# Kernel tuning notes

Hardware: AMD Instinct MI355X
Metric: run time of the kernel (lower is better)

The kernel has to match this reference:

```python
"""Hybrid bidirectional encoder trunk: 4 interleaved layers (multi-scale pooling mixer / 2-D neighbourhood attention), each followed by a squared-ReLU MLP, pre-RMSNorm, plain residuals, final RMSNorm.
The same parameter arrays are applied to two request groups.
Inputs:  x_prompt (BATCH, SEQ, D_MODEL), x_sample (DEC_BATCH, DEC_SEQ, D_MODEL), weights.
Outputs: (y_prompt (BATCH, SEQ, D_MODEL), y_sample (DEC_BATCH, DEC_SEQ, D_MODEL)).
"""
import jax, jax.numpy as jnp
from jax import lax
import numpy as np

D_MODEL = 1024
BATCH = 32
SEQ = 2048
DEPTH = 4
DEC_BATCH = 16
DEC_SEQ = 4096

GRID_W = 64
N_MIXERS = 2
POOL_WINDOWS = (2, 4, 8, 16)
N_POOL_GROUPS = 4
POOL_GROUP = D_MODEL // N_POOL_GROUPS
N_HEADS = 16
HEAD_DIM = D_MODEL // N_HEADS
WIN_ROWS = 8
WIN_COLS = 16
Q_BLOCK_COLS = 16
K_BLOCK_COLS = Q_BLOCK_COLS + WIN_COLS
N_COL_BLOCKS = GRID_W // Q_BLOCK_COLS
D_FF = 4 * D_MODEL
RMS_EPS = 1e-6
NEG_INF = -1e30
N_POOL_LAYERS = (DEPTH + 1) // 2
N_ATTN_LAYERS = DEPTH // 2


def rms_norm(x, g):
    xf = x.astype(jnp.float32)
    y = xf * lax.rsqrt(jnp.mean(xf * xf, axis=-1, keepdims=True) + RMS_EPS)
    return (y * g.astype(jnp.float32)).astype(x.dtype)


def pool_mixer(h, w_groups, scale):
    b, s, _ = h.shape
    hg = h.reshape(b, s, N_POOL_GROUPS, POOL_GROUP).astype(jnp.float32)
    cs = jnp.concatenate([jnp.zeros((b, 1, N_POOL_GROUPS, POOL_GROUP), jnp.float32),
                          jnp.cumsum(hg, axis=1)], axis=1)
    t = jnp.arange(s)[:, None]
    w = jnp.array(POOL_WINDOWS, dtype=jnp.int32)[None, :]
    lo = jnp.clip(t - w // 2, 0, s - 1)
    hi = jnp.clip(t + w // 2 - 1, 0, s - 1)
    g_idx = jnp.arange(N_POOL_GROUPS)[None, :]
    window_sum = cs[:, hi + 1, g_idx, :] - cs[:, lo, g_idx, :]
    count = (hi - lo + 1).astype(jnp.float32)[None, :, :, None]
    pooled = (window_sum / count - hg).astype(h.dtype)
    mixed = jnp.einsum('bsgc,gcd->bsgd', pooled, w_groups)
    return mixed.reshape(b, s, D_MODEL) * scale


def _column_structure():
    qc = np.arange(GRID_W).reshape(N_COL_BLOCKS, Q_BLOCK_COLS)
    kb_start = np.clip(np.arange(N_COL_BLOCKS) * Q_BLOCK_COLS - WIN_COLS // 2, 0, GRID_W - K_BLOCK_COLS)
    kc = kb_start[:, None] + np.arange(K_BLOCK_COLS)[None, :]
    win_start = np.clip(qc - WIN_COLS // 2, 0, GRID_W - WIN_COLS)
    col_valid = (kc[:, None, :] >= win_start[:, :, None]) & (kc[:, None, :] < win_start[:, :, None] + WIN_COLS)
    dc_idx = np.clip(kc[:, None, :] - qc[:, :, None] + WIN_COLS - 1, 0, 2 * WIN_COLS - 2)
    return kc, col_valid, dc_idx


def neighborhood_attention(h, w_qkv, w_o, rpb):
    b, s, _ = h.shape
    rows = s // GRID_W
    kr = min(WIN_ROWS, rows)
    qkv = h @ w_qkv
    q, k, v = jnp.split(qkv, 3, axis=-1)
    q = q.reshape(b, rows, GRID_W, N_HEADS, HEAD_DIM) * (HEAD_DIM ** -0.5)
    k = k.reshape(b, rows, GRID_W, N_HEADS, HEAD_DIM)
    v = v.reshape(b, rows, GRID_W, N_HEADS, HEAD_DIM)
    kc_np, col_valid_np, dc_idx_np = _column_structure()
    kc = jnp.asarray(kc_np)
    col_valid = jnp.asarray(col_valid_np)[:, :, None, :]
    dc_idx = jnp.asarray(dc_idx_np)[:, :, None, :]

    def row_block(args):
        r, q_row = args
        r0 = jnp.clip(r - kr // 2, 0, rows - kr)
        k_rows = lax.dynamic_slice_in_dim(k, r0, kr, axis=1)
        v_rows = lax.dynamic_slice_in_dim(v, r0, kr, axis=1)
        k_blk = k_rows[:, :, kc]
        v_blk = v_rows[:, :, kc]
        qb = q_row.reshape(b, N_COL_BLOCKS, Q_BLOCK_COLS, N_HEADS, HEAD_DIM)
        sc = jnp.einsum('bjqhd,brjchd->bhjqrc', qb, k_blk,
                        preferred_element_type=jnp.float32)
        dr_idx = (r0 + jnp.arange(kr) - r + WIN_ROWS - 1)[None, None, :, None]
        bias = rpb[:, dr_idx, dc_idx]
        sc = jnp.where(col_valid, sc + bias[None].astype(jnp.float32), NEG_INF)
        p = jax.nn.softmax(sc, axis=(-2, -1)).astype(v.dtype)
        o = jnp.einsum('bhjqrc,brjchd->bjqhd', p, v_blk)
        return o.reshape(b, GRID_W, D_MODEL)

    out = lax.map(row_block, (jnp.arange(rows), jnp.moveaxis(q, 1, 0)))
    out = jnp.moveaxis(out, 0, 1).reshape(b, s, D_MODEL)
    return out @ w_o


def trunk(x, norm_mix, pool_w, pool_scale, w_qkv, rpb, w_o, norm_mlp, w_up, w_down, norm_final):
    for i in range(DEPTH):
        h = rms_norm(x, norm_mix[i])
        j = i // N_MIXERS
        if i % N_MIXERS == 0:
            x = x + pool_mixer(h, pool_w[j], pool_scale[j])
        else:
            x = x + neighborhood_attention(h, w_qkv[j], w_o[j], rpb[j])
        h = rms_norm(x, norm_mlp[i])
        x = x + jnp.square(jax.nn.relu(h @ w_up[i])) @ w_down[i]
    return rms_norm(x, norm_final)


def setup_inputs(seed: int = 0) -> dict:
    key = jax.random.key(seed)
    ks = jax.random.split(key, 12)
    f32 = jnp.float32
    return {
        "x_prompt": jax.random.normal(ks[0], (BATCH, SEQ, D_MODEL), f32),
        "x_sample": jax.random.normal(ks[1], (DEC_BATCH, DEC_SEQ, D_MODEL), f32),
        "norm_mix": 1.0 + 0.02 * jax.random.normal(ks[2], (DEPTH, D_MODEL), f32),
        "pool_w": jax.random.normal(ks[3], (N_POOL_LAYERS, N_POOL_GROUPS, POOL_GROUP, POOL_GROUP), f32) * POOL_GROUP ** -0.5,
        "pool_scale": 1.0 + 0.02 * jax.random.normal(ks[4], (N_POOL_LAYERS, D_MODEL), f32),
        "w_qkv": jax.random.normal(ks[5], (N_ATTN_LAYERS, D_MODEL, 3 * D_MODEL), f32) * D_MODEL ** -0.5,
        "rpb": 0.1 * jax.random.normal(ks[6], (N_ATTN_LAYERS, N_HEADS, 2 * WIN_ROWS - 1, 2 * WIN_COLS - 1), f32),
        "w_o": jax.random.normal(ks[7], (N_ATTN_LAYERS, D_MODEL, D_MODEL), f32) * D_MODEL ** -0.5,
        "norm_mlp": 1.0 + 0.02 * jax.random.normal(ks[8], (DEPTH, D_MODEL), f32),
        "w_up": jax.random.normal(ks[9], (DEPTH, D_MODEL, D_FF), f32) * D_MODEL ** -0.5,
        "w_down": jax.random.normal(ks[10], (DEPTH, D_FF, D_MODEL), f32) * D_FF ** -0.5,
        "norm_final": 1.0 + 0.02 * jax.random.normal(ks[11], (D_MODEL,), f32),
    }


def reference(x_prompt, x_sample, norm_mix, pool_w, pool_scale, w_qkv, rpb, w_o, norm_mlp, w_up, w_down, norm_final):
    y_prompt = trunk(x_prompt, norm_mix, pool_w, pool_scale, w_qkv, rpb, w_o, norm_mlp, w_up, w_down, norm_final)
    y_sample = trunk(x_sample, norm_mix, pool_w, pool_scale, w_qkv, rpb, w_o, norm_mlp, w_up, w_down, norm_final)
    return (y_prompt, y_sample)
```

## Files before the change

kernel.hip:

```cpp
#include <hip/hip_runtime.h>
#include <hip/hip_cooperative_groups.h>
#include <cstdio>
#include <cstdint>
namespace cg = cooperative_groups;
namespace pg8 {
#define PG8_LAS __attribute__((address_space(3)))
typedef unsigned short bf16_t;
typedef short bf16x8 __attribute__((ext_vector_type(8)));
typedef float f32x4 __attribute__((ext_vector_type(4)));
typedef unsigned u32x4 __attribute__((ext_vector_type(4)));
constexpr int BM = 256, BK = 64, HALF = 128, HTB = HALF * BK * 2  , STAGE_BYTES = 8 * HTB, NXCD = 8, WGM = 8;

__host__ __device__ __forceinline__ int lds_byte(int r, int c) { const int st = (r >> 4) * 2 + (c >> 5), rr = r & 15, cc = c & 31, ob = rr * 64 + cc * 2; return st * 1024 + (ob ^ (((ob >> 9) & 1) << 5)); }
__host__ __device__ __forceinline__ void stage_rc(int b, int& R, int& C) { const int st = b / 1024, sb = b % 1024, swz = sb ^ (((sb >> 9) & 1) << 5); R = (st >> 1) * 16 + swz / 64; C = (st & 1) * 32 + (swz % 64) / 2; }
__host__ __device__ __forceinline__ int perm32(int rho) { const int n = rho >> 4, i = rho & 15; return 8 * (i >> 2) + 4 * n + (i & 3); }

struct Unit { int pm, pn; };
struct Gemm { const bf16_t* A; const bf16_t* Bt; int M, N, K; size_t a_pn_stride; int a_tiled; };

struct StaticOrder {
    int nM, nN, nwg, G, c;
    __host__ __device__ void init(int M, int N, int G_, int c_) { nM = M / BM; nN = N / BM; nwg = nM * nN; G = G_; c = c_; }
    __host__ __device__ bool next(int i, Unit& u) const {
        const long L = (long)i * G + c; if (L >= nwg) return false;
// ... 207 lines not shown
#undef PG8_BAR
#undef PG8_SCHED
}
}
#ifndef PG8_SP2
#define PG8_SP2 true
#endif
#ifndef PG8_ALIGN
#define PG8_ALIGN true
#endif

constexpr int NWAVES = 8;
constexpr int D = 1024, FF = 4096, NH = 16, HD = 64, DEPTH = 4;
constexpr int NTOK = 131072;
constexpr int GROUP_TOK = 65536;
#ifndef MK_CH
#define MK_CH 65536
#endif
constexpr int CH = MK_CH;
constexpr int NCHUNK = NTOK / CH;
constexpr float RMS_EPS = 1e-6f;
constexpr float LOG2E = 1.4426950408889634f;
static_assert(GROUP_TOK % CH == 0 && CH % 4096 == 0, "chunking");

constexpr size_t MiB = 1u << 20;
constexpr size_t WS_WPOOL = 2 * MiB;
constexpr size_t WS_WQKV = 4 * MiB;
constexpr size_t WS_WO = 16 * MiB;
constexpr size_t WS_WUP = 20 * MiB;
constexpr size_t WS_WDN = 52 * MiB;
constexpr size_t WS_XN = 96 * MiB;
constexpr size_t WS_PG = WS_XN + (size_t)CH * D * 2;
constexpr size_t WS_ACT = WS_PG + (size_t)CH * D * 2;
constexpr size_t WS_CTL = 0, CTL_ZERO_BYTES = 65536;
constexpr size_t WS_STAT = 86 * MiB;
static_assert(WS_STAT + 2 * (size_t)CH * 64 <= WS_XN, "stat arrays");
constexpr size_t WS_END = WS_ACT + (size_t)CH * FF * 2;
static_assert(WS_XN >= WS_WDN + 32 * MiB && WS_END <= 1024 * MiB, "d_ws map");

constexpr int RING_BYTES = 131072;
constexpr int BIAS_OFF = RING_BYTES;
constexpr int MISC_OFF = RING_BYTES + 4096;
constexpr int LDS_BYTES = 147456;

#define GAS __attribute__((address_space(1)))
#define LAS __attribute__((address_space(3)))
typedef unsigned short bf16;
typedef unsigned v4u __attribute__((ext_vector_type(4)));
typedef unsigned v2u __attribute__((ext_vector_type(2)));
typedef float f32x4 __attribute__((ext_vector_type(4)));
typedef short bf16x8 __attribute__((ext_vector_type(8)));
typedef short s16x4 __attribute__((ext_vector_type(4)));
#define LDS_WAIT() asm volatile("s_waitcnt lgkmcnt(0)" ::: "memory")
typedef float f32x2_t __attribute__((ext_vector_type(2))); typedef __bf16 bf16x2_t __attribute__((ext_vector_type(2)));
__device__ __forceinline__ unsigned pk2(float lo, float hi) { f32x2_t v = {lo, hi}; bf16x2_t b = __builtin_convertvector(v, bf16x2_t); return __builtin_bit_cast(unsigned, b); }
__device__ __forceinline__ float wave_sum(float v) {
#pragma unroll
    for (int o = 1; o < 64; o <<= 1) v += __shfl_xor(v, o);
    return v;
}

__device__ __forceinline__ void transpose_item(const float* W, int K, int N, bf16* WT, int row_off, const float* nscale, const float* kscale, LAS float* scr, int item, int lane) {
    const int nblk = N / 32, kb = item / nblk, nb = item % nblk, k0 = 64 * kb, n0 = 32 * nb;
    float wv[32];
#pragma unroll
    for (int i = 0; i < 32; ++i) wv[i] = W[(size_t)(k0 + 2 * i + (lane >> 5)) * N + n0 + (lane & 31)];
#pragma unroll
    for (int i = 0; i < 32; ++i) scr[(2 * i + (lane >> 5)) * 33 + (lane & 31)] = wv[i];
    LDS_WAIT(); asm volatile("" ::: "memory");
    const int c = lane & 7;
    float ks[8];
#pragma unroll
    for (int e = 0; e < 8; ++e) ks[e] = kscale ? kscale[k0 + 8 * c + e] : 1.f;
#pragma unroll
    for (int j = 0; j < 4; ++j) { const int n = (lane >> 3) + 8 * j; const LAS float* s = scr + (8 * c) * 33 + n;
        const float sc = nscale ? nscale[n0 + n] : 1.f;
        v4u o; o.x = pk2(s[0 * 33] * sc * ks[0], s[1 * 33] * sc * ks[1]); o.y = pk2(s[2 * 33] * sc * ks[2], s[3 * 33] * sc * ks[3]); o.z = pk2(s[4 * 33] * sc * ks[4], s[5 * 33] * sc * ks[5]); o.w = pk2(s[6 * 33] * sc * ks[6], s[7 * 33] * sc * ks[7]);
        { const int ng = row_off + n0 + n, nr = ng & 127, cc = nr & 31, slot = (((cc >> 2) & 1) << 4) | ((cc >> 3) << 2) | (cc & 3), kk = k0 + 8 * c;
          *(GAS v4u*)((GAS char*)WT + ((size_t)(((ng >> 8) * 2 + ((ng >> 7) & 1)) * (K >> 6) + (kk >> 6)) << 14) + pg8::lds_byte((nr & ~31) + slot, kk & 63)) = o; } }
    LDS_WAIT(); asm volatile("" ::: "memory");
}

struct Ptrs {
    const float *x_in[2], *norm_mix, *pool_w, *pool_scale, *w_qkv, *rpb, *w_o, *norm_mlp, *w_up, *w_down, *norm_final;
    float* out; unsigned char* ws;
};

__device__ __forceinline__ void prologue(const Ptrs& P, LAS unsigned char* lds, int gw, int NGW, int wave, int lane) {
    LAS float* scr = (LAS float*)(lds + wave * 16384);
    bf16* WPOOL = (bf16*)(P.ws + WS_WPOOL); bf16* WQKV = (bf16*)(P.ws + WS_WQKV); bf16* WO = (bf16*)(P.ws + WS_WO); bf16* WUP = (bf16*)(P.ws + WS_WUP); bf16* WDN = (bf16*)(P.ws + WS_WDN);
    constexpr int I_POOL = (256 / 64) * (256 / 32), I_QKV = (D / 64) * (3 * D / 32), I_O = (D / 64) * (D / 32), I_UP = (D / 64) * (FF / 32), I_DN = (FF / 64) * (D / 32);
    constexpr int NITEMS = 8 * I_POOL + 2 * I_QKV + 2 * I_O + 4 * I_UP + 4 * I_DN;
    for (int it = gw; it < NITEMS; it += NGW) {
        int r = it;
        if (r < 8 * I_POOL) { const int mtx = r / I_POOL, j = mtx >> 2, g = mtx & 3; transpose_item(P.pool_w + (size_t)mtx * 65536, 256, 256, WPOOL + (size_t)j * 1024 * 256, g * 256, P.pool_scale + j * 1024 + g * 256, nullptr, scr, r % I_POOL, lane); continue; } r -= 8 * I_POOL;
        if (r < 2 * I_QKV) { const int j = r / I_QKV; transpose_item(P.w_qkv + (size_t)j * D * 3 * D, D, 3 * D, WQKV + (size_t)j * 3 * D * D, 0, nullptr, P.norm_mix + (2 * j + 1) * D, scr, r % I_QKV, lane); continue; } r -= 2 * I_QKV;
        if (r < 2 * I_O) { const int j = r / I_O; transpose_item(P.w_o + (size_t)j * D * D, D, D, WO + (size_t)j * D * D, 0, nullptr, nullptr, scr, r % I_O, lane); continue; } r -= 2 * I_O;
        if (r < 4 * I_UP) { const int j = r / I_UP; transpose_item(P.w_up + (size_t)j * D * FF, D, FF, WUP + (size_t)j * D * FF, 0, nullptr, P.norm_mlp + j * D, scr, r % I_UP, lane); continue; } r -= 4 * I_UP;
        { const int j = r / I_DN; transpose_item(P.w_down + (size_t)j * D * FF, FF, D, WDN + (size_t)j * D * FF, 0, nullptr, nullptr, scr, r % I_DN, lane); }
    }
}

__device__ __forceinline__ void norm_rows_f32_inplace(float* x, const float* gain, int nrows, int gw, int NGW, int lane) {
    f32x4 g[4];
#pragma unroll
    for (int j = 0; j < 4; ++j) g[j] = *((const f32x4*)gain + lane + 64 * j);
    for (int m = gw * 4; m < nrows; m += NGW * 4) {
        GAS f32x4* xr = (GAS f32x4*)(x + (size_t)m * D) + lane;
        f32x4 v[4][4];
#pragma unroll
        for (int r = 0; r < 4; ++r)
#pragma unroll
            for (int j = 0; j < 4; ++j) v[r][j] = xr[r * 256 + 64 * j];
        __builtin_amdgcn_sched_barrier(0);
#pragma unroll
        for (int r = 0; r < 4; ++r) { float s = 0.f;
#pragma unroll
            for (int j = 0; j < 4; ++j) s += (v[r][j].x * v[r][j].x + v[r][j].y * v[r][j].y) + (v[r][j].z * v[r][j].z + v[r][j].w * v[r][j].w);
            const float rr = 1.0f / sqrtf(wave_sum(s) * (1.f / D) + RMS_EPS);
#pragma unroll
            for (int j = 0; j < 4; ++j) xr[r * 256 + 64 * j] = v[r][j] * rr * g[j]; }
    }
}

constexpr int PT = 32, PROWS = 48;
typedef float f32x2v __attribute__((ext_vector_type(2)));
__device__ __forceinline__ f32x2v bfpair(unsigned u) { return (f32x2v){__builtin_bit_cast(float, u << 16), __builtin_bit_cast(float, u & 0xffff0000u)}; }
struct f32x8 { f32x4 lo, hi; };
__device__ __forceinline__ f32x8 bf8(const v4u u) { f32x8 r; r.lo = (f32x4){__builtin_bit_cast(float, u.x << 16), __builtin_bit_cast(float, u.x & 0xffff0000u), __builtin_bit_cast(float, u.y << 16), __builtin_bit_cast(float, u.y & 0xffff0000u)};
    r.hi = (f32x4){__builtin_bit_cast(float, u.z << 16), __builtin_bit_cast(float, u.z & 0xffff0000u), __builtin_bit_cast(float, u.w << 16), __builtin_bit_cast(float, u.w & 0xffff0000u)}; return r; }
__device__ __forceinline__ v4u pack8(const f32x4 a, const f32x4 b) { v4u o; o.x = pk2(a[0], a[1]); o.y = pk2(a[2], a[3]); o.z = pk2(b[0], b[1]); o.w = pk2(b[2], b[3]); return o; }
template <int W> __device__ __forceinline__ void pool_rows_interior(const LAS v4u* hrow, GAS v4u* po) {
    constexpr int HW = W / 2; constexpr float INV = 1.0f / (float)W;
    f32x4 sl = {0.f, 0.f, 0.f, 0.f}, sh = {0.f, 0.f, 0.f, 0.f};
#pragma unroll
    for (int o = -HW; o < HW; ++o) { const f32x8 h = bf8(hrow[(8 + o) * 128]); sl += h.lo; sh += h.hi; }
    __builtin_amdgcn_sched_barrier(0);
#pragma unroll
    for (int i = 0; i < 8; ++i) {
        const f32x8 c = bf8(hrow[(8 + i) * 128]);
        po[(size_t)i * 32] = pack8(sl * INV - c.lo, sh * INV - c.hi);
        if (i + 1 < 8) { const f32x8 a = bf8(hrow[(8 + i + HW) * 128]), b = bf8(hrow[(8 + i - HW) * 128]); sl += a.lo - b.lo; sh += a.hi - b.hi; }
        __builtin_amdgcn_sched_barrier(0);
    }
}
__device__ __forceinline__ void pool_load_rows(f32x4 (&v)[6][4], const float* x, int m0, int seq_len, int wave, int lane) {
    const int sb = m0 / seq_len * seq_len, t0 = m0 - sb;
#pragma unroll
    for (int k = 0; k < 6; ++k) { const int t = min(max(t0 - 8 + wave + NWAVES * k, 0), seq_len - 1);
        const GAS f32x4* xr = (const GAS f32x4*)(x + (size_t)(sb + t) * D) + lane;
#pragma unroll
        for (int j = 0; j < 4; ++j) v[k][j] = xr[64 * j]; }
}
__device__ __forceinline__ void pool_phase(LAS unsigned char* lds, const float* x, const float* gain, bf16* Pg, int seq_len, int vcu, int G, int tid, int wave, int lane) {
    f32x4 v[6][4];
    if (vcu < CH / PT) pool_load_rows(v, x, vcu * PT, seq_len, wave, lane);
    for (int tile = vcu; tile < CH / PT; tile += G) {
        const int m0 = tile * PT;
        const int sb = m0 / seq_len * seq_len;
        const int t0 = m0 - sb;
        f32x4 g[4];
#pragma unroll
        for (int j = 0; j < 4; ++j) g[j] = *((const GAS f32x4*)gain + lane + 64 * j);
#pragma unroll
        for (int k = 0; k < 6; ++k) { float s = 0.f;
#pragma unroll
            for (int j = 0; j < 4; ++j) s += (v[k][j].x * v[k][j].x + v[k][j].y * v[k][j].y) + (v[k][j].z * v[k][j].z + v[k][j].w * v[k][j].w);
            const float r = 1.0f / sqrtf(wave_sum(s) * (1.f / D) + RMS_EPS);
            LAS v2u* hr = (LAS v2u*)(lds + (wave + NWAVES * k) * 2048) + lane;
#pragma unroll
            for (int j = 0; j < 4; ++j) { v2u o; o.x = pk2(v[k][j].x * r * g[j].x, v[k][j].y * r * g[j].y); o.y = pk2(v[k][j].z * r * g[j].z, v[k][j].w * r * g[j].w); hr[64 * j] = o; } }
        __syncthreads();
        if (tile + G < CH / PT) { pool_load_rows(v, x, (tile + G) * PT, seq_len, wave, lane); __builtin_amdgcn_sched_barrier(0); }
        {
            const int pg = wave & 3, part = (lane >> 5) + 2 * (wave >> 2), oc = lane & 31, pw = 2 << pg, phw = pw >> 1;
            const LAS v4u* hrow = (const LAS v4u*)(lds + (8 * part) * 2048 + pg * 512 + oc * 16);
            GAS v4u* po = (GAS v4u*)(Pg + ((size_t)pg * CH + m0 + 8 * part) * 256 + oc * 8);
            if (t0 >= 8 && t0 + PT + 8 <= seq_len) {
                switch (pg) { case 0: pool_rows_interior<2>(hrow, po); break; case 1: pool_rows_interior<4>(hrow, po); break; case 2: pool_rows_interior<8>(hrow, po); break; default: pool_rows_interior<16>(hrow, po); break; }
            } else {
                for (int i = 0; i < 8; ++i) {
                    const int t = t0 + 8 * part + i;
                    const int lo = max(t - phw, 0), hi = min(t + phw - 1, seq_len - 1);
                    f32x4 sl = {0.f, 0.f, 0.f, 0.f}, sh = {0.f, 0.f, 0.f, 0.f};
                    for (int q = lo; q <= hi; ++q) { const f32x8 h = bf8(hrow[(8 + q - t + i) * 128]); sl += h.lo; sh += h.hi; }
                    const f32x8 c = bf8(hrow[(8 + i) * 128]);
                    const float inv = 1.0f / (float)(hi - lo + 1);
                    po[(size_t)i * 32] = pack8(sl * inv - c.lo, sh * inv - c.hi);
                }
            }
        }
        __syncthreads();
    }
}

#define RLX_AGENT __ATOMIC_RELAXED, __HIP_MEMORY_SCOPE_AGENT
#define XB_TMO      128
#define XB_XCNT(j)  (256  + 64 * (j))
#define XB_XSUB(j)  (1280 + 64 * (j))
#define XB_XGEN(j)  (2304 + 64 * (j))
#define XB_TOP      3328
#define XB_TOPGEN   3392
#define XCD_BAR_WORDS 3456
#define XB_SPIN_CAP (1u << 18)

__device__ __forceinline__ unsigned xb_ld(unsigned* p)              { return __hip_atomic_load(p, __ATOMIC_RELAXED, __HIP_MEMORY_SCOPE_AGENT); }
__device__ __forceinline__ unsigned xb_add(unsigned* p, unsigned v) { return __hip_atomic_fetch_add(p, v, __ATOMIC_RELAXED, __HIP_MEMORY_SCOPE_AGENT); }
__device__ __forceinline__ unsigned xb_xcc_id() { return (unsigned)__builtin_amdgcn_s_getreg((3 << 11) | 20) & 0xFu; }
#define XB_SPIN(cond, bar) do { unsigned _sp = 0; while (cond) { __builtin_amdgcn_s_sleep(1); \
    if ((++_sp & 255u) == 0u) { if (xb_ld(&(bar)[XB_TMO])) break; if (_sp > XB_SPIN_CAP) { atomicAdd(&(bar)[XB_TMO], 1u); break; } } } } while (0)

struct XcdBarrier {
    unsigned* bar; unsigned x;
    volatile LAS unsigned* st;
};

__device__ __forceinline__ XcdBarrier xcd_barrier_post(unsigned* bar, volatile LAS unsigned* st) {
    XcdBarrier b; b.bar = bar; b.x = xb_xcc_id(); b.st = st;
    if (threadIdx.x == 0) (void)xb_add(&bar[XB_XCNT(b.x)], 1u);
    return b;
}
__device__ __forceinline__ void xcd_barrier_complete(unsigned* bar, unsigned x, unsigned& nloc, unsigned& nx) {
    const unsigned G = gridDim.x * gridDim.y * gridDim.z;
    unsigned sum, cnt, mine, sp = 0u;
    for (;;) {
        sum = 0u; cnt = 0u; mine = 0u;
#pragma unroll
        for (unsigned j = 0; j < 16; ++j) { const unsigned c = xb_ld(&bar[XB_XCNT(j)]); sum += c; cnt += (c > 0u) ? 1u : 0u; mine = (j == x) ? c : mine; }
        if (sum == G) break;
        __builtin_amdgcn_s_sleep(1);
        if ((++sp & 255u) == 0u) { if (xb_ld(&bar[XB_TMO])) break; if (sp > XB_SPIN_CAP) { atomicAdd(&bar[XB_TMO], 1u); break; } }
    }
    nloc = mine > 0u ? mine : 1u; nx = cnt > 0u ? cnt : 1u;
}

__device__ __forceinline__ void xcd_barrier(const XcdBarrier& b) {
    asm volatile("s_waitcnt vmcnt(0)" ::: "memory");
    __syncthreads();
    if (threadIdx.x == 0) {
        unsigned* bar = b.bar;
        __builtin_amdgcn_s_waitcnt(0);
        unsigned nloc = b.st[0], nx = b.st[1];
        if (nloc == 0u) { xcd_barrier_complete(bar, b.x, nloc, nx); b.st[0] = nloc; b.st[1] = nx; }
        const unsigned old = xb_add(&bar[XB_XSUB(b.x)], 1u);
        const unsigned gen = old / nloc;
        if (old + 1u == (gen + 1u) * nloc) {
            __builtin_amdgcn_fence(__ATOMIC_RELEASE, "agent");
            asm volatile("s_waitcnt vmcnt(0)" ::: "memory");
            const unsigned og = xb_add(&bar[XB_TOP], 1u);
            const unsigned tg = og / nx;
            if (og + 1u == (tg + 1u) * nx) xb_add(&bar[XB_TOPGEN], 1u);
            else XB_SPIN(xb_ld(&bar[XB_TOPGEN]) == tg, bar);
            __builtin_amdgcn_fence(__ATOMIC_ACQUIRE, "agent");
            xb_add(&bar[XB_XGEN(b.x)], 1u);
            asm volatile("s_waitcnt vmcnt(0)" ::: "memory");
        } else {
            XB_SPIN(xb_ld(&bar[XB_XGEN(b.x)]) == gen, bar);
            __builtin_amdgcn_fence(__ATOMIC_ACQUIRE, "agent");
            asm volatile("s_waitcnt vmcnt(0)" ::: "memory");
        }
    }
    __syncthreads();
}


__device__ __forceinline__ unsigned cvtpk(float lo, float hi) { return pk2(lo, hi); }
__device__ __forceinline__ s16x4 vtr(const LAS unsigned char* p) { return __builtin_bit_cast(s16x4, __builtin_amdgcn_ds_read_tr16_b64_v4i16((LAS s16x4*)p)); }
__device__ __forceinline__ void attn_phase(LAS unsigned char* lds, bf16* Qb, const bf16* Kb, const bf16* Vb, const float* rpb_l, int seq_len, int G, int bx, int tid, int wave, int lane) {
    const int fr = lane & 15, fq = lane >> 4;
    const int rows = seq_len >> 6, rows_shift = (seq_len == 2048) ? 5 : 6;
    constexpr int NI = (CH / 64) * 8;
    int nx, xc, lc, per;
    if ((G & 7) == 0) { nx = G >> 3; xc = bx & 7; lc = bx >> 3; per = NI >> 3; } else { nx = G; xc = 0; lc = bx; per = NI; }
    LAS float* bias = (LAS float*)(lds + BIAS_OFF);
    const int qb = wave & 3, hh = wave >> 2;
    const int qc = (qb < 3) ? (8 + 16 * qb + fr) : (fr < 8 ? fr : 48 + fr);
    const int a0 = (qb < 3) ? qb : 0, a1 = (qb < 3) ? qb + 1 : 3;
    const int wst = min(max(qc - 8, 0), 48);
    const int q4 = (lane & 15) >> 2, p4 = lane & 3;
    bool sel[4];
#pragma unroll
    for (int i = 0; i < 4; ++i) sel[i] = (qb < 3) ? (4 * fq + i >= fr) : (fr < 8);
    int voff[4];
#pragma unroll
    for (int i3 = 0; i3 < 4; ++i3) voff[i3] = (lane >> 4) * D + (((lane & 15) ^ (((lane >> 4) << 2) | i3)) * 8);
    if (lc >= per) return;
    int id = xc * per + lc;
    int r = id & (rows - 1), hp = (id >> rows_shift) & 7, tb = (id >> (rows_shift + 3)) * seq_len, r0 = min(max(r - 4, 0), rows - 8);
    bf16x8 qf0, qf1, kf[4][2][2];
    float bnext[2];
#define ATT_PREFETCH() do { \
        const int h_ = 2 * hp + hh; const size_t qo_ = (size_t)(tb + r * 64 + qc) * D + h_ * 64; \
        qf0 = *(const GAS bf16x8*)(Qb + qo_ + 8 * fq); qf1 = *(const GAS bf16x8*)(Qb + qo_ + 32 + 8 * fq); \
        const bf16* kb_ = Kb + ((size_t)(h_ * 8 + fq) * CH + (tb + r0 * 64 + fr)) * 8; \
        _Pragma("unroll") for (int kr = 0; kr < 4; ++kr) _Pragma("unroll") for (int ai = 0; ai < 2; ++ai) { const bf16* kp = kb_ + (kr * 64 + 16 * (ai ? a1 : a0)) * 8; kf[kr][ai][0] = *(const GAS bf16x8*)kp; kf[kr][ai][1] = *(const GAS bf16x8*)(kp + (size_t)4 * CH * 8); } \
        bnext[0] = rpb_l[hp * 930 + tid] * LOG2E; bnext[1] = (tid + 512 < 930) ? rpb_l[hp * 930 + tid + 512] * LOG2E : 0.f; } while (0)
#define ATT_BIAS_WRITE() do { bias[tid] = bnext[0]; if (tid + 512 < 930) bias[tid + 512] = bnext[1]; } while (0)
    ATT_PREFETCH();
    ATT_BIAS_WRITE();
    for (int loc = lc; loc < per; loc += nx) {
        const int h = 2 * hp + hh;
        const size_t qoff = (size_t)(tb + r * 64 + qc) * D + h * 64;
        const bf16* kbase = Kb + ((size_t)(h * 8 + fq) * CH + (tb + r0 * 64 + fr)) * 8;
        const int drb = r0 - r + 7;
        __syncthreads();
        {
            const int a = wave >> 1, ub = (wave & 1) * 2;
#pragma unroll
            for (int i = 0; i < 16; ++i) { const int kr = 2 * (ub + (i >> 3)) + (i & 1), cb = 16 * a + 4 * ((i & 7) >> 1);
                const bf16* src = Vb + (size_t)(tb + (r0 + kr) * 64 + cb) * D + hp * 128 + voff[i & 3];
                __builtin_amdgcn_global_load_lds((const unsigned*)src, (LAS unsigned*)(lds + (wave * 16 + i) * 1024), 16, 0, 0); }
        }
        f32x4 S[8];
        float mx = -3.0e38f;
        const LAS float* bptr[4];
#pragma unroll
        for (int i = 0; i < 4; ++i) { const int kc = 16 * (sel[i] ? a0 : a1) + 4 * fq + i; bptr[i] = bias + hh * 465 + drb * 31 + min(max(kc - qc + 15, 0), 30); }
#pragma unroll
        for (int kr = 0; kr < 8; ++kr) {
            f32x4 z0 = {0.f, 0.f, 0.f, 0.f}, z1 = {0.f, 0.f, 0.f, 0.f};
            z0 = __builtin_amdgcn_mfma_f32_16x16x32_bf16(kf[kr & 3][0][0], qf0, z0, 0, 0, 0);
            z0 = __builtin_amdgcn_mfma_f32_16x16x32_bf16(kf[kr & 3][0][1], qf1, z0, 0, 0, 0);
            z1 = __builtin_amdgcn_mfma_f32_16x16x32_bf16(kf[kr & 3][1][0], qf0, z1, 0, 0, 0);
            z1 = __builtin_amdgcn_mfma_f32_16x16x32_bf16(kf[kr & 3][1][1], qf1, z1, 0, 0, 0);
            f32x4 z;
#pragma unroll
            for (int i = 0; i < 4; ++i) { z[i] = (sel[i] ? z0[i] : z1[i]) + bptr[i][kr * 31]; mx = fmaxf(mx, z[i]); }
            S[kr] = z;
            if (kr < 4) {
#pragma unroll
                for (int ai = 0; ai < 2; ++ai) { const bf16* kp = kbase + ((kr + 4) * 64 + 16 * (ai ? a1 : a0)) * 8; kf[kr & 3][ai][0] = *(const GAS bf16x8*)kp; kf[kr & 3][ai][1] = *(const GAS bf16x8*)(kp + (size_t)4 * CH * 8); }
            }
        }
        mx = fmaxf(mx, __shfl_xor(mx, 16)); mx = fmaxf(mx, __shfl_xor(mx, 32));
        float sum = 0.f;
#pragma unroll
        for (int kr = 0; kr < 8; ++kr)
#pragma unroll
            for (int i = 0; i < 4; ++i) { const float p = __builtin_amdgcn_exp2f(S[kr][i] - mx); S[kr][i] = p; sum += p; }
        sum += __shfl_xor(sum, 16); sum += __shfl_xor(sum, 32);
        bf16x8 pf[4][2];
#pragma unroll
        for (int u = 0; u < 4; ++u)
#pragma unroll
            for (int ai = 0; ai < 2; ++ai) {
                float pa[2][4];
#pragma unroll
                for (int t = 0; t < 2; ++t)
#pragma unroll
                    for (int i = 0; i < 4; ++i) pa[t][i] = (sel[i] == (ai == 0)) ? S[2 * u + t][i] : 0.f;
                v4u pw; pw.x = cvtpk(pa[0][0], pa[0][1]); pw.y = cvtpk(pa[0][2], pa[0][3]); pw.z = cvtpk(pa[1][0], pa[1][1]); pw.w = cvtpk(pa[1][2], pa[1][3]);
                pf[u][ai] = __builtin_bit_cast(bf16x8, pw); }
        asm volatile("s_waitcnt vmcnt(0)" ::: "memory");
        __syncthreads();
        const int nloc = loc + nx; const bool has_next = nloc < per;
        const int r_cur = r, tb_cur = tb;
        if (has_next) { id = xc * per + nloc; r = id & (rows - 1); hp = (id >> rows_shift) & 7; tb = (id >> (rows_shift + 3)) * seq_len; r0 = min(max(r - 4, 0), rows - 8); ATT_PREFETCH(); }
        (void)r_cur; (void)tb_cur;
        f32x4 O[4];
#pragma unroll
        for (int c = 0; c < 4; ++c) O[c] = (f32x4){0.f, 0.f, 0.f, 0.f};
        const LAS unsigned char* vb[2][2][4];
#pragma unroll
        for (int ai = 0; ai < 2; ++ai)
#pragma unroll
            for (int t = 0; t < 2; ++t)
#pragma unroll
                for (int c = 0; c < 4; ++c) { const int rho = 8 * fq + 4 * t + q4, chn = 2 * (4 * hh + c) + (p4 >> 1);
                    vb[ai][t][c] = lds + (ai ? a1 : a0) * 32768 + 256 * rho + 16 * (chn ^ (((rho & 3) << 2) | ((rho >> 2) & 3))) + 8 * (p4 & 1); }
#pragma unroll
        for (int u = 0; u < 4; ++u) {
#pragma unroll
            for (int ai = 0; ai < 2; ++ai) {
#pragma unroll
                for (int c = 0; c < 4; ++c) {
                    const s16x4 v0 = vtr(vb[ai][0][c] + u * 8192), v1 = vtr(vb[ai][1][c] + u * 8192);
                    const bf16x8 vf = __builtin_shufflevector(v0, v1, 0, 1, 2, 3, 4, 5, 6, 7);
                    O[c] = __builtin_amdgcn_mfma_f32_16x16x32_bf16(vf, pf[u][ai], O[c], 0, 0, 0);
                }
            }
        }
        const float inv = 1.0f / sum;
#pragma unroll
        for (int c = 0; c < 4; ++c) { v2u w; w.x = cvtpk(O[c][0] * inv, O[c][1] * inv); w.y = cvtpk(O[c][2] * inv, O[c][3] * inv);
            *(GAS v2u*)(Qb + qoff + 16 * c + 4 * fq) = w; }
        if (has_next) ATT_BIAS_WRITE();
    }
    __syncthreads();
#undef ATT_PREFETCH
#undef ATT_BIAS_WRITE
}
enum { K_POOL = 1, K_GEMM_RES = 3, K_GEMM_QKV = 4, K_GEMM_UP = 5, K_ATTN = 6, K_FINAL = 7 };
enum { F_A_X = 1, F_A_IN = 2, F_AUX_X = 4, F_AUX_IN = 8, F_NOX = 16, F_B16 = 32 };
struct Ph { int kind, flags, N, K; const void* A; const void* B; void* C; const void* aux; float* st; float* rs; unsigned long long a_pn_stride, pad; };
constexpr int PPC = 19;
struct Args { Ptrs p; Ph tab[PPC]; };
__global__ void __launch_bounds__(NWAVES * 64, 2) fwd_megakernel(Args args) {
    extern __shared__ __attribute__((aligned(16))) unsigned char lds_raw[];
    cg::grid_group grid = cg::this_grid();
    LAS unsigned char* lds = (LAS unsigned char*)lds_raw;
    volatile LAS unsigned* MISC = (volatile LAS unsigned*)(lds + MISC_OFF);
    for (int u = threadIdx.x; u < 32; u += NWAVES * 64) MISC[u] = 0u;
    __syncthreads();
    const XcdBarrier bar = xcd_barrier_post((unsigned*)(args.p.ws + WS_CTL), MISC + 8);
    {
        const int tid = threadIdx.x, lane = tid & 63, wave = __builtin_amdgcn_readfirstlane(tid >> 6);
        const int G = gridDim.x, bx = blockIdx.x;
        const int vcu = (G % 8 == 0) ? (bx % 8) * (G / 8) + bx / 8 : bx;
        prologue(args.p, lds, vcu * NWAVES + wave, G * NWAVES, wave, lane);
    }
    grid.sync();

    for (int ph = 0; ph < NCHUNK * PPC; ++ph) {
        int tid = threadIdx.x; asm volatile("" : "+v"(tid));
        int G = gridDim.x, bx = blockIdx.x; asm volatile("" : "+s"(G), "+s"(bx));
        const int lane = tid & 63, wave = __builtin_amdgcn_readfirstlane(tid >> 6);
        const int vcu = (G % 8 == 0) ? (bx % 8) * (G / 8) + bx / 8 : bx;
        const int gw = vcu * NWAVES + wave, NGW = G * NWAVES;
        const int ck = ph / PPC, idx = ph - ck * PPC;
        const Ph d = args.tab[idx];
        const int tok0 = ck * CH, grp = tok0 / GROUP_TOK, seq_len = grp ? 4096 : 2048;
        const float* xin = args.p.x_in[grp] + (size_t)(tok0 - grp * GROUP_TOK) * D;
        float* X = args.p.out + (size_t)tok0 * D;
        const void* A = (d.flags & F_A_X) ? (const void*)X : (d.flags & F_A_IN) ? (const void*)xin : d.A;
        const void* aux = (d.flags & F_AUX_X) ? (const void*)X : (d.flags & F_AUX_IN) ? (const void*)xin : d.aux;
#define KIND_IS(x) ([&]() { int kd_ = d.kind; asm volatile("" : "+s"(kd_)); return kd_ == (x); }())
        if (0) {}
        else if (KIND_IS(K_POOL)) { { int tid2 = threadIdx.x; asm volatile("" : "+v"(tid2));
            pool_phase(lds, (const float*)A, (const float*)aux, (bf16*)d.C, seq_len, vcu, G, tid2, __builtin_amdgcn_readfirstlane(tid2 >> 6), tid2 & 63); } }
        else if (KIND_IS(K_GEMM_RES)) { pg8::Gemm g{(const bf16*)A, (const bf16*)d.B, CH, d.N, d.K, (size_t)d.a_pn_stride, d.K == FF  }; pg8::StaticOrder S; S.init(CH, d.N, G, bx);
            pg8::EpiRes E{(const float*)aux, (d.flags & F_NOX) ? nullptr : X, (bf16*)d.C, d.st, D, d.rs, (d.flags & F_B16) ? (const bf16*)args.p.ws + WS_XN / 2 : nullptr};
            pg8::gemm_phase<pg8::EpiRes, pg8::StaticOrder, false, PG8_SP2>(lds, g, S, E, tid); }
        else if (KIND_IS(K_GEMM_QKV)) { pg8::Gemm g{(const bf16*)A, (const bf16*)d.B, CH, d.N, d.K, 0, 1  }; pg8::StaticOrder S; S.init(CH, d.N, G, bx);
            pg8::EpiBf16<0, true> E{(bf16*)d.C, D, D, (size_t)CH * D, 0.125f * LOG2E, d.st, 0};
            pg8::gemm_phase<pg8::EpiBf16<0, true>, pg8::StaticOrder, PG8_ALIGN, PG8_SP2>(lds, g, S, E, tid); }
        else if (KIND_IS(K_GEMM_UP)) { pg8::Gemm g{(const bf16*)A, (const bf16*)d.B, CH, d.N, d.K, 0, 1  }; pg8::StaticOrder S; S.init(CH, d.N, G, bx);
            pg8::EpiBf16<2, false> E{(bf16*)d.C, FF, 0, 0, 1.f, nullptr, 1};
            pg8::gemm_phase<pg8::EpiBf16<2, false>, pg8::StaticOrder, PG8_ALIGN, PG8_SP2>(lds, g, S, E, tid); }
        else if (KIND_IS(K_ATTN)) { attn_phase(lds, (bf16*)d.C, (const bf16*)d.C + (size_t)CH * D, (const bf16*)d.C + 2 * (size_t)CH * D, (const float*)aux, seq_len, G, bx, tid, wave, lane); }
        else { norm_rows_f32_inplace(X, (const float*)aux, CH, gw, NGW, lane); }
#undef KIND_IS
        if (d.kind != K_FINAL) xcd_barrier(bar);
    }
}

extern "C" void kernel_launch(void* const* d_in, const int* in_sizes, int n_in, void* d_out, int out_size, void* d_ws, size_t ws_size, hipStream_t stream) {
    static int grid = 0;
    if (grid == 0) {
        if (n_in != 12 || in_sizes[0] != GROUP_TOK * D || in_sizes[1] != GROUP_TOK * D || out_size != NTOK * D || ws_size < WS_END) {
            fprintf(stderr, "kernel_launch: unexpected shapes (n_in %d, out %d, ws %zu < %zu); nothing launched\n", n_in, out_size, ws_size, (size_t)WS_END); grid = -1; return; }
        int dev = 0, cus = 0, per_cu = 0;
        if (hipGetDevice(&dev) != hipSuccess || hipDeviceGetAttribute(&cus, hipDeviceAttributeMultiprocessorCount, dev) != hipSuccess) { fprintf(stderr, "kernel_launch: device query failed\n"); grid = -1; return; }
        if (hipFuncSetAttribute((const void*)fwd_megakernel, hipFuncAttributeMaxDynamicSharedMemorySize, LDS_BYTES) != hipSuccess) { fprintf(stderr, "kernel_launch: hipFuncSetAttribute failed\n"); grid = -1; return; }
        if (hipOccupancyMaxActiveBlocksPerMultiprocessor(&per_cu, (const void*)fwd_megakernel, NWAVES * 64, LDS_BYTES) != hipSuccess || per_cu < 1) { fprintf(stderr, "kernel_launch: occupancy query gave %d\n", per_cu); per_cu = 1; }
        (void)hipGetLastError();
        grid = cus * per_cu;
    }
    if (grid < 0) return;
    if (hipMemsetAsync((char*)d_ws + WS_CTL, 0, CTL_ZERO_BYTES, stream) != hipSuccess) { fprintf(stderr, "kernel_launch: hipMemsetAsync failed\n"); return; }
    Args a{};
    Ptrs& p = a.p;
    p.x_in[0] = (const float*)d_in[0]; p.x_in[1] = (const float*)d_in[1]; p.norm_mix = (const float*)d_in[2]; p.pool_w = (const float*)d_in[3]; p.pool_scale = (const float*)d_in[4];
    p.w_qkv = (const float*)d_in[5]; p.rpb = (const float*)d_in[6]; p.w_o = (const float*)d_in[7]; p.norm_mlp = (const float*)d_in[8]; p.w_up = (const float*)d_in[9];
    p.w_down = (const float*)d_in[10]; p.norm_final = (const float*)d_in[11]; p.out = (float*)d_out; p.ws = (unsigned char*)d_ws;
    unsigned char* ws = (unsigned char*)d_ws;
    bf16* WPOOL = (bf16*)(ws + WS_WPOOL); bf16* WQKV = (bf16*)(ws + WS_WQKV); bf16* WO = (bf16*)(ws + WS_WO); bf16* WUP = (bf16*)(ws + WS_WUP); bf16* WDN = (bf16*)(ws + WS_WDN);
    bf16* XN = (bf16*)(ws + WS_XN); bf16* PG = (bf16*)(ws + WS_PG); bf16* QB = (bf16*)(ws + WS_ACT); bf16* HB = (bf16*)(ws + WS_ACT);
    float* SA = (float*)(ws + WS_STAT); float* SB = SA + (size_t)CH * 16;
    int n = 0;
    auto add = [&](int kind, int flags, int N, int K, const void* A, const void* B, void* C, const void* aux, float* st, float* rs, unsigned long long aps) {
        Ph& d = a.tab[n++]; d.kind = kind; d.flags = flags; d.N = N; d.K = K; d.A = A; d.B = B; d.C = C; d.aux = aux; d.st = st; d.rs = rs; d.a_pn_stride = aps; d.pad = 0; };
    for (int layer = 0; layer < DEPTH; ++layer) {
        const int j = layer >> 1;
        if ((layer & 1) == 0) {
            add(K_POOL, layer == 0 ? F_A_IN : F_A_X, 0, 0, nullptr, nullptr, PG, p.norm_mix + layer * D, nullptr, nullptr, 0);
            add(K_GEMM_RES, (layer == 0 ? F_AUX_IN : F_AUX_X) | F_NOX, D, 256, PG, WPOOL + (size_t)j * 1024 * 256, XN, nullptr, SA, nullptr, (unsigned long long)CH * 256 * 2);
        } else {
            add(K_GEMM_QKV, 0, 3 * D, D, XN, WQKV + (size_t)j * 3 * D * D, QB, nullptr, SB, nullptr, 0);
            add(K_ATTN, 0, 0, 0, nullptr, nullptr, QB, p.rpb + (size_t)j * NH * 15 * 31, nullptr, nullptr, 0);
            add(K_GEMM_RES, F_B16 | F_NOX, D, D, QB, WO + (size_t)j * D * D, XN, nullptr, SA, nullptr, 0);
        }
        add(K_GEMM_UP, 0, FF, D, XN, WUP + (size_t)layer * D * FF, HB, nullptr, SA, nullptr, 0);
        add(K_GEMM_RES, F_B16 | ((layer & 1) == 0 ? F_NOX : 0), D, FF, HB, WDN + (size_t)layer * D * FF, (layer & 1) == 0 ? XN : nullptr, nullptr, SB, SA, 0);
    }
    add(K_FINAL, 0, 0, 0, nullptr, nullptr, nullptr, p.norm_final, nullptr, nullptr, 0);
    if (n != PPC) { fprintf(stderr, "kernel_launch: phase table has %d entries, expected %d\n", n, PPC); return; }
    void* kargs[] = {&a};
    hipError_t e = hipLaunchCooperativeKernel((const void*)fwd_megakernel, dim3(grid), dim3(NWAVES * 64), kargs, LDS_BYTES, stream);
    if (e != hipSuccess) fprintf(stderr, "kernel_launch: cooperative launch failed: %s (grid %d)\n", hipGetErrorString(e), grid);
}
```

Before: 12.07 ms.

## Keep residual stream in bf16 tiled buffer between layers; pool reads bf16 with precomputed stats

Layer 2's pooling phase now reads the residual stream from the bf16 tiled XN buffer and takes RMS statistics from per-row partial sums written by the preceding GEMM epilogue, instead of the fp32 output buffer. The down-projection of every layer except the last writes to XN without touching the fp32 X, so fp32 residual traffic is dropped for intermediate layers. The phase descriptor is read by reference instead of copied, and the F_A_X/F_AUX_X paths are removed. The residual is now carried in bf16 between layers, which lowers precision and trades fp32 reads and writes for bf16 tiled loads.

```diff
diff --git a/kernel.hip b/kernel.hip
--- a/kernel.hip
+++ b/kernel.hip
@@ -383,13 +383,35 @@
 #pragma unroll
         for (int j = 0; j < 4; ++j) v[k][j] = xr[64 * j]; }
 }
-__device__ __forceinline__ void pool_phase(LAS unsigned char* lds, const float* x, const float* gain, bf16* Pg, int seq_len, int vcu, int G, int tid, int wave, int lane) {
-    f32x4 v[6][4];
-    if (vcu < CH / PT) pool_load_rows(v, x, vcu * PT, seq_len, wave, lane);
+__device__ __forceinline__ void pool_load_rows_b16(v4u (&w)[6][2], float (&sv)[6], const bf16* xn, const float* st, int m0, int seq_len, int wave, int lane) {
+    const int sb = m0 / seq_len * seq_len, t0 = m0 - sb;
+    int wv = wave; asm volatile("" : "+v"(wv));
+#pragma unroll
+    for (int k = 0; k < 6; ++k) { const int row = sb + min(max(t0 - 8 + wv + NWAVES * k, 0), seq_len - 1);
+#pragma unroll
+        for (int j = 0; j < 2; ++j) { const int q = lane + 64 * j;
+            w[k][j] = *(const GAS v4u*)((const char*)xn + ((size_t)(((row >> 8) * 2 + ((row >> 7) & 1)) * 16 + (q >> 3)) << 14) + pg8::lds_byte(row & 127, 8 * (q & 7))); }
+        sv[k] = st[(size_t)row * 16 + (lane & 15)]; }
+}
+template <bool B16> __device__ __forceinline__ void pool_phase(LAS unsigned char* lds, const float* x, const bf16* xn16, const float* st16, const float* gain, bf16* Pg, int seq_len, int vcu, int G, int tid, int wave, int lane) {
+    f32x4 v[B16 ? 1 : 6][4];
+    v4u w16[B16 ? 6 : 1][2]; float sv[6];
+    if (vcu < CH / PT) { if constexpr (B16) pool_load_rows_b16(w16, sv, xn16, st16, vcu * PT, seq_len, wave, lane); else pool_load_rows(v, x, vcu * PT, seq_len, wave, lane); }
     for (int tile = vcu; tile < CH / PT; tile += G) {
         const int m0 = tile * PT;
         const int sb = m0 / seq_len * seq_len;
         const int t0 = m0 - sb;
+        if constexpr (B16) {
+            f32x4 g16[2][2];
+#pragma unroll
+            for (int j = 0; j < 2; ++j) { g16[j][0] = *(const GAS f32x4*)(gain + 8 * (lane + 64 * j)); g16[j][1] = *(const GAS f32x4*)(gain + 8 * (lane + 64 * j) + 4); }
+#pragma unroll
+            for (int k = 0; k < 6; ++k) { float ss = sv[k]; ss += __shfl_xor(ss, 1); ss += __shfl_xor(ss, 2); ss += __shfl_xor(ss, 4); ss += __shfl_xor(ss, 8);
+                const float r = 1.0f / sqrtf(ss * (1.f / D) + RMS_EPS);
+                LAS v4u* hr = (LAS v4u*)(lds + (wave + NWAVES * k) * 2048) + lane;
+#pragma unroll
+                for (int j = 0; j < 2; ++j) { const f32x8 h = bf8(w16[k][j]); hr[64 * j] = pack8(h.lo * r * g16[j][0], h.hi * r * g16[j][1]); } }
+        } else {
         f32x4 g[4];
 #pragma unroll
         for (int j = 0; j < 4; ++j) g[j] = *((const GAS f32x4*)gain + lane + 64 * j);
@@ -401,8 +423,9 @@
             LAS v2u* hr = (LAS v2u*)(lds + (wave + NWAVES * k) * 2048) + lane;
 #pragma unroll
             for (int j = 0; j < 4; ++j) { v2u o; o.x = pk2(v[k][j].x * r * g[j].x, v[k][j].y * r * g[j].y); o.y = pk2(v[k][j].z * r * g[j].z, v[k][j].w * r * g[j].w); hr[64 * j] = o; } }
+        }
         __syncthreads();
-        if (tile + G < CH / PT) { pool_load_rows(v, x, (tile + G) * PT, seq_len, wave, lane); __builtin_amdgcn_sched_barrier(0); }
+        if (tile + G < CH / PT) { if constexpr (B16) pool_load_rows_b16(w16, sv, xn16, st16, (tile + G) * PT, seq_len, wave, lane); else pool_load_rows(v, x, (tile + G) * PT, seq_len, wave, lane); __builtin_amdgcn_sched_barrier(0); }
         {
             const int pg = wave & 3, part = (lane >> 5) + 2 * (wave >> 2), oc = lane & 31, pw = 2 << pg, phw = pw >> 1;
             const LAS v4u* hrow = (const LAS v4u*)(lds + (8 * part) * 2048 + pg * 512 + oc * 16);
@@ -649,16 +672,17 @@
         const int vcu = (G % 8 == 0) ? (bx % 8) * (G / 8) + bx / 8 : bx;
         const int gw = vcu * NWAVES + wave, NGW = G * NWAVES;
         const int ck = ph / PPC, idx = ph - ck * PPC;
-        const Ph d = args.tab[idx];
+        const Ph& d = args.tab[idx];
         const int tok0 = ck * CH, grp = tok0 / GROUP_TOK, seq_len = grp ? 4096 : 2048;
         const float* xin = args.p.x_in[grp] + (size_t)(tok0 - grp * GROUP_TOK) * D;
         float* X = args.p.out + (size_t)tok0 * D;
-        const void* A = (d.flags & F_A_X) ? (const void*)X : (d.flags & F_A_IN) ? (const void*)xin : d.A;
-        const void* aux = (d.flags & F_AUX_X) ? (const void*)X : (d.flags & F_AUX_IN) ? (const void*)xin : d.aux;
+        const void* A = (d.flags & F_A_IN) ? (const void*)xin : d.A;
+        const void* aux = (d.flags & F_AUX_IN) ? (const void*)xin : d.aux;
 #define KIND_IS(x) ([&]() { int kd_ = d.kind; asm volatile("" : "+s"(kd_)); return kd_ == (x); }())
         if (0) {}
         else if (KIND_IS(K_POOL)) { { int tid2 = threadIdx.x; asm volatile("" : "+v"(tid2));
-            pool_phase(lds, (const float*)A, (const float*)aux, (bf16*)d.C, seq_len, vcu, G, tid2, __builtin_amdgcn_readfirstlane(tid2 >> 6), tid2 & 63); } }
+            if (d.flags & F_B16) pool_phase<true>(lds, nullptr, (const bf16*)d.A, d.st, (const float*)aux, (bf16*)d.C, seq_len, vcu, G, tid2, __builtin_amdgcn_readfirstlane(tid2 >> 6), tid2 & 63);
+            else pool_phase<false>(lds, (const float*)A, nullptr, nullptr, (const float*)aux, (bf16*)d.C, seq_len, vcu, G, tid2, __builtin_amdgcn_readfirstlane(tid2 >> 6), tid2 & 63); } }
         else if (KIND_IS(K_GEMM_RES)) { pg8::Gemm g{(const bf16*)A, (const bf16*)d.B, CH, d.N, d.K, (size_t)d.a_pn_stride, d.K == FF  }; pg8::StaticOrder S; S.init(CH, d.N, G, bx);
             pg8::EpiRes E{(const float*)aux, (d.flags & F_NOX) ? nullptr : X, (bf16*)d.C, d.st, D, d.rs, (d.flags & F_B16) ? (const bf16*)args.p.ws + WS_XN / 2 : nullptr};
             pg8::gemm_phase<pg8::EpiRes, pg8::StaticOrder, false, PG8_SP2>(lds, g, S, E, tid); }
@@ -704,15 +728,15 @@
     for (int layer = 0; layer < DEPTH; ++layer) {
         const int j = layer >> 1;
         if ((layer & 1) == 0) {
-            add(K_POOL, layer == 0 ? F_A_IN : F_A_X, 0, 0, nullptr, nullptr, PG, p.norm_mix + layer * D, nullptr, nullptr, 0);
-            add(K_GEMM_RES, (layer == 0 ? F_AUX_IN : F_AUX_X) | F_NOX, D, 256, PG, WPOOL + (size_t)j * 1024 * 256, XN, nullptr, SA, nullptr, (unsigned long long)CH * 256 * 2);
+            add(K_POOL, layer == 0 ? F_A_IN : F_B16, 0, 0, layer == 0 ? nullptr : (const void*)XN, nullptr, PG, p.norm_mix + layer * D, layer == 0 ? nullptr : SB, nullptr, 0);
+            add(K_GEMM_RES, (layer == 0 ? F_AUX_IN : F_B16) | F_NOX, D, 256, PG, WPOOL + (size_t)j * 1024 * 256, XN, nullptr, SA, nullptr, (unsigned long long)CH * 256 * 2);
         } else {
             add(K_GEMM_QKV, 0, 3 * D, D, XN, WQKV + (size_t)j * 3 * D * D, QB, nullptr, SB, nullptr, 0);
             add(K_ATTN, 0, 0, 0, nullptr, nullptr, QB, p.rpb + (size_t)j * NH * 15 * 31, nullptr, nullptr, 0);
             add(K_GEMM_RES, F_B16 | F_NOX, D, D, QB, WO + (size_t)j * D * D, XN, nullptr, SA, nullptr, 0);
         }
         add(K_GEMM_UP, 0, FF, D, XN, WUP + (size_t)layer * D * FF, HB, nullptr, SA, nullptr, 0);
-        add(K_GEMM_RES, F_B16 | ((layer & 1) == 0 ? F_NOX : 0), D, FF, HB, WDN + (size_t)layer * D * FF, (layer & 1) == 0 ? XN : nullptr, nullptr, SB, SA, 0);
+        add(K_GEMM_RES, F_B16 | (layer != DEPTH - 1 ? F_NOX : 0), D, FF, HB, WDN + (size_t)layer * D * FF, layer != DEPTH - 1 ? XN : nullptr, nullptr, SB, SA, 0);
     }
     add(K_FINAL, 0, 0, 0, nullptr, nullptr, nullptr, p.norm_final, nullptr, nullptr, 0);
     if (n != PPC) { fprintf(stderr, "kernel_launch: phase table has %d entries, expected %d\n", n, PPC); return; }
```

Result: no change. 11.97 ms (-0.8%).
